# Optimization experiments

Hardware: AMD Instinct MI355X
Metric: run time of the kernel (lower is better)

## Reference

```python
"""Hybrid decoder trunk: 4 layers of an interleaved + parallel hybrid with Hymba-style meta tokens.

Even layers: RG-LRU (Griffin) and chunked gated linear attention (GLA) run as parallel head
groups behind one combined input projection and one output projection. Odd layers: multi-head
latent attention (DeepSeek-V3 MLA) with a decoupled rotary key. Every branch is gated
Mamba-block style by a SiLU path of its own width. Pre-RMSNorm, plain residual adds, final RMSNorm.

Inputs : x (BATCH, SEQ, D_MODEL) float32, positions (BATCH, SEQ) int32, learned parameters.
Output : (BATCH, SEQ, D_MODEL); the 16 prepended meta tokens are dropped.
"""
import jax, jax.numpy as jnp
from jax import lax
import numpy as np

D_MODEL = 1024
BATCH = 8
SEQ = 2048
DEPTH = 4

N_META = 16
EPS = 1e-6
RNN_WIDTH = D_MODEL
RNN_BLOCKS = 8
RNN_BLOCK = RNN_WIDTH // RNN_BLOCKS
CONV_WIDTH = 4
RGLRU_C = 8.0
GLA_HEADS = 4
GLA_DK = D_MODEL // 2 // GLA_HEADS
GLA_DV = D_MODEL // GLA_HEADS
GLA_GATE_RANK = 16
GLA_TAU = 16.0
GLA_CHUNK = 64
MLA_HEADS = 16
MLA_NOPE = 64
MLA_ROPE = 32
MLA_V = 64
MLA_Q_RANK = D_MODEL // 2
MLA_KV_RANK = D_MODEL // 4
ROPE_BASE = 10000.0
Q_BLOCK = 128

N_AB = (DEPTH + 1) // 2
N_C = DEPTH // 2

EVEN_SPLITS = (RNN_WIDTH, RNN_WIDTH, GLA_HEADS * GLA_DK, GLA_HEADS * GLA_DK,
               GLA_HEADS * GLA_DV, GLA_GATE_RANK, GLA_HEADS * GLA_DV)
EVEN_IN = sum(EVEN_SPLITS)
EVEN_MIX = RNN_WIDTH + GLA_HEADS * GLA_DV
ODD_SPLITS = (MLA_Q_RANK, MLA_KV_RANK, MLA_ROPE, MLA_HEADS * MLA_V)
ODD_IN = sum(ODD_SPLITS)
ODD_MIX = MLA_HEADS * MLA_V


def _split(t, sizes):
    idx = np.cumsum(sizes)[:-1].tolist()
    return jnp.split(t, idx, axis=-1)


def rmsnorm(x, g):
    xf = x.astype(jnp.float32)
    y = xf * lax.rsqrt(jnp.mean(xf * xf, axis=-1, keepdims=True) + EPS)
    return (y * g.astype(jnp.float32)).astype(x.dtype)


def apply_rope(x, cos, sin):
    xf = x.astype(jnp.float32)
    x1, x2 = jnp.split(xf, 2, axis=-1)
    return jnp.concatenate([x1 * cos - x2 * sin, x2 * cos + x1 * sin], axis=-1).astype(x.dtype)


def causal_conv(x, w, b):
    T = x.shape[1]
    xp = jnp.pad(x, ((0, 0), (CONV_WIDTH - 1, 0), (0, 0)))
    y = xp[:, 0:T] * w[0]
    for k in range(1, CONV_WIDTH):
        y = y + xp[:, k:k + T] * w[k]
    return y + b


def rglru(x, gate_a_w, gate_a_b, gate_x_w, gate_x_b, lam):
    B, T, _ = x.shape
    xf = x.astype(jnp.float32)
    xb = xf.reshape(B, T, RNN_BLOCKS, RNN_BLOCK)
    r = jax.nn.sigmoid(jnp.einsum('btgi,gij->btgj', xb, gate_a_w.astype(jnp.float32)).reshape(B, T, RNN_WIDTH)
                       + gate_a_b.astype(jnp.float32))
    i = jax.nn.sigmoid(jnp.einsum('btgi,gij->btgj', xb, gate_x_w.astype(jnp.float32)).reshape(B, T, RNN_WIDTH)
                       + gate_x_b.astype(jnp.float32))
    log_a = -RGLRU_C * r * jax.nn.softplus(-lam.astype(jnp.float32))
    a = jnp.exp(log_a)
    u = jnp.sqrt(-jnp.expm1(2.0 * log_a)) * (i * xf)

    def combine(e1, e2):
        a1, b1 = e1
        a2, b2 = e2
        return a1 * a2, a2 * b1 + b2

    _, h = lax.associative_scan(combine, (a, u), axis=1)
    return h.astype(x.dtype)


def gla_chunked(q, k, v, log_alpha):
    B, T, H, DK = q.shape
    DV = v.shape[-1]
    dtype = v.dtype
    pad = (-N_META) % GLA_CHUNK
    padf = lambda t: jnp.pad(t.astype(jnp.float32), ((0, 0), (pad, 0), (0, 0), (0, 0)))
    q, k, v, la = padf(q), padf(k), padf(v), padf(log_alpha)
    Tp = T + pad
    N = Tp // GLA_CHUNK

    def chunks(t):
        return t.reshape(B, N, GLA_CHUNK, H, t.shape[-1]).transpose(1, 0, 3, 2, 4)

    q, k, v, la = chunks(q), chunks(k), chunks(v), chunks(la)
    b = jnp.cumsum(la, axis=3)
    b_last = b[:, :, :, -1:, :]
    q_dec = q * jnp.exp(b)
    k_inv = k * jnp.exp(-b)
    k_end = k * jnp.exp(b_last - b)
    causal = jnp.tril(jnp.ones((GLA_CHUNK, GLA_CHUNK), dtype=bool))
    s = jnp.where(causal, jnp.einsum('nbhcd,nbhsd->nbhcs', q_dec, k_inv), 0.0)
    o_intra = jnp.einsum('nbhcs,nbhse->nbhce', s, v)

    def step(S, inp):
        qd, ke, vv, bl = inp
        o = jnp.einsum('bhcd,bhde->bhce', qd, S)
        S = jnp.exp(bl)[:, :, 0, :, None] * S + jnp.einsum('bhcd,bhce->bhde', ke, vv)
        return S, o

    S0 = jnp.zeros((B, H, DK, DV), jnp.float32)
    _, o_inter = lax.scan(step, S0, (q_dec, k_end, v, b_last))
    o = (o_intra + o_inter).transpose(1, 0, 3, 2, 4).reshape(B, Tp, H, DV)[:, pad:]
    return o.astype(dtype)


def ab_mixer(h, w_in, conv_w, conv_b, gate_a_w, gate_a_b, gate_x_w, gate_x_b, lam,
             alpha_w, alpha_b, gla_norm, w_out):
    B, T, _ = h.shape
    xa, ga, q, k, v, ad, gb = _split(h @ w_in, EVEN_SPLITS)
    ya = rglru(causal_conv(xa, conv_w, conv_b), gate_a_w, gate_a_b, gate_x_w, gate_x_b, lam)
    ya = ya * jax.nn.silu(ga)
    q = q.reshape(B, T, GLA_HEADS, GLA_DK) * (GLA_DK ** -0.5)
    k = k.reshape(B, T, GLA_HEADS, GLA_DK)
    v = v.reshape(B, T, GLA_HEADS, GLA_DV)
    log_alpha = jax.nn.log_sigmoid((ad @ alpha_w + alpha_b).astype(jnp.float32)) / GLA_TAU
    log_alpha = log_alpha.reshape(B, T, GLA_HEADS, GLA_DK)
    ob = rmsnorm(gla_chunked(q, k, v, log_alpha), gla_norm).reshape(B, T, GLA_HEADS * GLA_DV)
    ob = ob * jax.nn.silu(gb)
    return jnp.concatenate([ya, ob], axis=-1) @ w_out


def causal_mla_attention(q_nope, q_rope, k_nope, k_rope, v):
    T = q_nope.shape[1]
    Tp = -(-T // Q_BLOCK) * Q_BLOCK
    padt = lambda t: jnp.pad(t, ((0, 0), (0, Tp - T)) + ((0, 0),) * (t.ndim - 2))
    q_nope, q_rope, k_nope, k_rope, v = map(padt, (q_nope, q_rope, k_nope, k_rope, v))
    scale = (MLA_NOPE + MLA_ROPE) ** -0.5
    outs = []
    for n in range(Tp // Q_BLOCK):
        q0, q1 = n * Q_BLOCK, (n + 1) * Q_BLOCK
        s = (jnp.einsum('bqhd,bkhd->bhqk', q_nope[:, q0:q1], k_nope[:, :q1])
             + jnp.einsum('bqhr,bkr->bhqk', q_rope[:, q0:q1], k_rope[:, :q1]))
        s = s.astype(jnp.float32) * scale
        qi = jnp.arange(q0, q1)[:, None]
        ki = jnp.arange(q1)[None, :]
        s = jnp.where(ki <= qi, s, -jnp.inf)
        p = jax.nn.softmax(s, axis=-1).astype(v.dtype)
        outs.append(jnp.einsum('bhqk,bkhd->bqhd', p, v[:, :q1]))
    return jnp.concatenate(outs, axis=1)[:, :T]


def mla_mixer(h, w_in, q_norm, w_q_up, kv_norm, w_kv_up, w_out, cos, sin):
    B, T, _ = h.shape
    cq, ckv, k_rope, gate = _split(h @ w_in, ODD_SPLITS)
    q = (rmsnorm(cq, q_norm) @ w_q_up).reshape(B, T, MLA_HEADS, MLA_NOPE + MLA_ROPE)
    q_nope, q_rope = q[..., :MLA_NOPE], q[..., MLA_NOPE:]
    kv = (rmsnorm(ckv, kv_norm) @ w_kv_up).reshape(B, T, MLA_HEADS, MLA_NOPE + MLA_V)
    k_nope, v = kv[..., :MLA_NOPE], kv[..., MLA_NOPE:]
    q_rope = apply_rope(q_rope, cos[:, :, None, :], sin[:, :, None, :])
    k_rope = apply_rope(k_rope, cos, sin)
    o = causal_mla_attention(q_nope, q_rope, k_nope, k_rope, v).reshape(B, T, ODD_MIX)
    return (o * jax.nn.silu(gate)) @ w_out


def setup_inputs(seed: int = 0) -> dict:
    key = jax.random.key(seed)
    ks = iter(jax.random.split(key, 32))
    nrm = lambda shape, scale: jax.random.normal(next(ks), shape, jnp.float32) * scale
    u = jax.random.uniform(next(ks), (N_AB, RNN_WIDTH), jnp.float32, 0.9, 0.999)
    s = u ** (1.0 / RGLRU_C)
    lam = jnp.log(s) - jnp.log1p(-s)
    return {
        "x": nrm((BATCH, SEQ, D_MODEL), 1.0),
        "positions": jnp.broadcast_to(jnp.arange(SEQ, dtype=jnp.int32)[None], (BATCH, SEQ)),
        "meta_tokens": nrm((N_META, D_MODEL), 1.0),
        "ab_norm": 1.0 + nrm((N_AB, D_MODEL), 0.1),
        "ab_w_in": nrm((N_AB, D_MODEL, EVEN_IN), D_MODEL ** -0.5),
        "ab_conv_w": nrm((N_AB, CONV_WIDTH, RNN_WIDTH), CONV_WIDTH ** -0.5),
        "ab_conv_b": nrm((N_AB, RNN_WIDTH), 0.01),
        "ab_gate_a_w": nrm((N_AB, RNN_BLOCKS, RNN_BLOCK, RNN_BLOCK), RNN_BLOCK ** -0.5),
        "ab_gate_a_b": nrm((N_AB, RNN_WIDTH), 0.01),
        "ab_gate_x_w": nrm((N_AB, RNN_BLOCKS, RNN_BLOCK, RNN_BLOCK), RNN_BLOCK ** -0.5),
        "ab_gate_x_b": nrm((N_AB, RNN_WIDTH), 0.01),
        "ab_lru_lambda": lam,
        "ab_alpha_w": nrm((N_AB, GLA_GATE_RANK, GLA_HEADS * GLA_DK), GLA_GATE_RANK ** -0.5),
        "ab_alpha_b": nrm((N_AB, GLA_HEADS * GLA_DK), 0.1),
        "ab_gla_norm": 1.0 + nrm((N_AB, GLA_DV), 0.1),
        "ab_w_out": nrm((N_AB, EVEN_MIX, D_MODEL), EVEN_MIX ** -0.5),
        "c_norm": 1.0 + nrm((N_C, D_MODEL), 0.1),
        "c_w_in": nrm((N_C, D_MODEL, ODD_IN), D_MODEL ** -0.5),
        "c_q_norm": 1.0 + nrm((N_C, MLA_Q_RANK), 0.1),
        "c_w_q_up": nrm((N_C, MLA_Q_RANK, MLA_HEADS * (MLA_NOPE + MLA_ROPE)), MLA_Q_RANK ** -0.5),
        "c_kv_norm": 1.0 + nrm((N_C, MLA_KV_RANK), 0.1),
        "c_w_kv_up": nrm((N_C, MLA_KV_RANK, MLA_HEADS * (MLA_NOPE + MLA_V)), MLA_KV_RANK ** -0.5),
        "c_w_out": nrm((N_C, ODD_MIX, D_MODEL), ODD_MIX ** -0.5),
        "final_norm": 1.0 + nrm((D_MODEL,), 0.1),
    }


def reference(x, positions, meta_tokens, ab_norm, ab_w_in, ab_conv_w, ab_conv_b, ab_gate_a_w,
              ab_gate_a_b, ab_gate_x_w, ab_gate_x_b, ab_lru_lambda, ab_alpha_w, ab_alpha_b,
              ab_gla_norm, ab_w_out, c_norm, c_w_in, c_q_norm, c_w_q_up, c_kv_norm, c_w_kv_up,
              c_w_out, final_norm):
    B = x.shape[0]
    meta = jnp.broadcast_to(meta_tokens.astype(x.dtype)[None], (B, N_META, D_MODEL))
    h = jnp.concatenate([meta, x], axis=1)
    meta_pos = jnp.broadcast_to(jnp.arange(N_META, dtype=positions.dtype)[None], (B, N_META))
    pos = jnp.concatenate([meta_pos, positions + N_META], axis=1)
    inv_freq = ROPE_BASE ** (-jnp.arange(0, MLA_ROPE, 2, dtype=jnp.float32) / MLA_ROPE)
    ang = pos.astype(jnp.float32)[..., None] * inv_freq
    cos, sin = jnp.cos(ang), jnp.sin(ang)
    for layer in range(DEPTH):
        j = layer // 2
        if layer % 2 == 0:
            h = h + ab_mixer(rmsnorm(h, ab_norm[j]), ab_w_in[j], ab_conv_w[j], ab_conv_b[j],
                             ab_gate_a_w[j], ab_gate_a_b[j], ab_gate_x_w[j], ab_gate_x_b[j],
                             ab_lru_lambda[j], ab_alpha_w[j], ab_alpha_b[j], ab_gla_norm[j],
                             ab_w_out[j])
        else:
            h = h + mla_mixer(rmsnorm(h, c_norm[j]), c_w_in[j], c_q_norm[j], c_w_q_up[j],
                              c_kv_norm[j], c_w_kv_up[j], c_w_out[j], cos, sin)
    h = rmsnorm(h, final_norm)
    return h[:, N_META:]
```

## Files before the change

### kernel.hip

```cpp
#include <hip/hip_runtime.h>
#include <hip/hip_cooperative_groups.h>
#include <cstdio>
#include <cmath>
namespace cg = cooperative_groups;

typedef unsigned short bf16_t;
typedef short bf16x8 __attribute__((ext_vector_type(8)));
typedef float f32x4 __attribute__((ext_vector_type(4)));
typedef unsigned u32x4 __attribute__((ext_vector_type(4)));
typedef unsigned u32x2 __attribute__((ext_vector_type(2)));

constexpr int T_ = 2064;
constexpr int M_ = 8 * T_;
constexpr int TP_ = 2112;
constexpr float EPS_ = 1e-6f;
constexpr int SMEM_BYTES = 75776;
constexpr float QSCALE_MLA = 0.10206207261596575f * 1.4426950408889634f;

constexpr size_t W_PER_J = 11796480;
constexpr size_t W_IN_E = 0, W_OUT_E = 5373952, W_IN_O = 7471104, W_Q = 9437184, W_KV = 10223616, W_O = 10747904;

struct Params {
  const float* x; const int* positions; const float* meta;
  const float *ab_norm, *ab_w_in, *ab_conv_w, *ab_conv_b, *ab_gate_a_w, *ab_gate_a_b, *ab_gate_x_w, *ab_gate_x_b,
// ... 86 lines not shown
    XcdBarrier b; b.bar = bar; b.x = xb_xcc_id(); b.st = st;
    if (threadIdx.x == 0) (void)xb_add(&bar[XB_XCNT(b.x)], 1u);
    return b;
}
__device__ __forceinline__ void xcd_barrier_complete(unsigned* bar, unsigned x, unsigned& nloc, unsigned& nx) {
    const unsigned G = gridDim.x * gridDim.y * gridDim.z;
    unsigned sum, cnt, mine, sp = 0u;
    for (;;) {
        sum = 0u; cnt = 0u; mine = 0u;
#pragma unroll
        for (unsigned j = 0; j < 16; ++j) { const unsigned c = xb_ld(&bar[XB_XCNT(j)]); sum += c; cnt += (c > 0u) ? 1u : 0u; mine = (j == x) ? c : mine; }
        if (sum == G) break;
        __builtin_amdgcn_s_sleep(1);
        if ((++sp & 255u) == 0u) { if (xb_ld(&bar[XB_TMO])) break; if (sp > XB_SPIN_CAP) { atomicAdd(&bar[XB_TMO], 1u); break; } }
    }
    nloc = mine > 0u ? mine : 1u; nx = cnt > 0u ? cnt : 1u;
}
__device__ __forceinline__ void xcd_barrier(const XcdBarrier& b) {
    asm volatile("s_waitcnt vmcnt(0)" ::: "memory");
    __syncthreads();
    if (threadIdx.x == 0) {
        unsigned* bar = b.bar;
        __builtin_amdgcn_s_waitcnt(0);
        unsigned nloc = b.st[0], nx = b.st[1];
        if (nloc == 0u) { xcd_barrier_complete(bar, b.x, nloc, nx); b.st[0] = nloc; b.st[1] = nx; }
        const unsigned old = xb_add(&bar[XB_XSUB(b.x)], 1u);
        const unsigned gen = old / nloc;
        if (old + 1u == (gen + 1u) * nloc) {
            __builtin_amdgcn_fence(__ATOMIC_RELEASE, "agent");
            asm volatile("s_waitcnt vmcnt(0)" ::: "memory");
            const unsigned og = xb_add(&bar[XB_TOP], 1u);
            const unsigned tg = og / nx;
            if (og + 1u == (tg + 1u) * nx) xb_add(&bar[XB_TOPGEN], 1u);
            else XB_SPIN(xb_ld(&bar[XB_TOPGEN]) == tg, bar);
            __builtin_amdgcn_fence(__ATOMIC_ACQUIRE, "agent");
            xb_add(&bar[XB_XGEN(b.x)], 1u);
            asm volatile("s_waitcnt vmcnt(0)" ::: "memory");
        } else {
            XB_SPIN(xb_ld(&bar[XB_XGEN(b.x)]) == gen, bar);
            __builtin_amdgcn_fence(__ATOMIC_ACQUIRE, "agent");
            asm volatile("s_waitcnt vmcnt(0)" ::: "memory");
        }
    }
    __syncthreads();
}


__device__ __forceinline__ int map_even_in(int n) { return n < 4096 ? n : (n < 5120 ? n + 16 : (n < 5136 ? n - 1024 : -1)); }
__device__ __forceinline__ int map_odd_in(int n) { return n < 768 ? n : (n < 1792 ? n + 32 : (n < 1824 ? n - 1024 : -1)); }

__device__ __forceinline__ void convert_tile(const float* __restrict__ src, int K, int Nsrc, bf16_t* __restrict__ dst,
                                             int kind, const float* __restrict__ g, int tile) {
  float* tl = (float*)smem;
  const int nkt = K >> 6;
  const int ntile = tile / nkt, ktile = tile - ntile * nkt;
  const int n0 = ntile * 64, k0 = ktile * 64;
  const int tid = opaque_tid();
  const int nl = tid & 63, kq = tid >> 6;
  const int n = n0 + nl;
  const int sc = kind == 0 ? map_even_in(n) : (kind == 1 ? map_odd_in(n) : n);
  float cs = 1.f;
  if (kind == 0 && n >= 2048 && n < 2560) cs = 0.08838834764831845f;
  if (kind == 2) cs = QSCALE_MLA;
#pragma unroll
  for (int i = 0; i < 16; ++i) {
    const int kl = kq + 4 * i;
    float v = 0.f;
    if (sc >= 0) {
      v = src[(size_t)(k0 + kl) * Nsrc + sc] * cs;
      if (g) v *= g[k0 + kl];
    }
    tl[kl * 65 + nl] = v;
  }
  __syncthreads();
#pragma unroll
  for (int i = 0; i < 2; ++i) {
    const int c = tid + 256 * i;
    const int nl2 = c >> 3, kc = c & 7;
    float v[8];
#pragma unroll
    for (int jj = 0; jj < 8; ++jj) v[jj] = tl[(kc * 8 + jj) * 65 + nl2];
    u32x4 pk;
    pk.x = cvt_pk_bf16(v[0], v[1]); pk.y = cvt_pk_bf16(v[2], v[3]); pk.z = cvt_pk_bf16(v[4], v[5]); pk.w = cvt_pk_bf16(v[6], v[7]);
    *(u32x4*)(dst + (size_t)(n0 + nl2) * K + k0 + kc * 8) = pk;
  }
  __syncthreads();
}

__device__ __forceinline__ void phase_prologue(const Params& p, const WS& ws) {
  for (int id = opaque_bid(); id < 5760; id += gridDim.x) {
    const int j = id / 2880; int r = id - j * 2880;
    bf16_t* wb = ws.W + (size_t)j * W_PER_J;
    if (r < 1312) convert_tile(p.ab_w_in + (size_t)j * 1024 * 5136, 1024, 5136, wb + W_IN_E, 0, p.ab_norm + j * 1024, r);
    else if ((r -= 1312) < 512) convert_tile(p.ab_w_out + (size_t)j * 2048 * 1024, 2048, 1024, wb + W_OUT_E, 3, nullptr, r);
    else if ((r -= 512) < 480) convert_tile(p.c_w_in + (size_t)j * 1024 * 1824, 1024, 1824, wb + W_IN_O, 1, p.c_norm + j * 1024, r);
    else if ((r -= 480) < 192) convert_tile(p.c_w_q_up + (size_t)j * 512 * 1536, 512, 1536, wb + W_Q, 2, p.c_q_norm + j * 512, r);
    else if ((r -= 192) < 128) convert_tile(p.c_w_kv_up + (size_t)j * 256 * 2048, 256, 2048, wb + W_KV, 3, p.c_kv_norm + j * 256, r);
    else { r -= 128; convert_tile(p.c_w_out + (size_t)j * 1024 * 1024, 1024, 1024, wb + W_O, 3, nullptr, r); }
  }
  const size_t gtid = (size_t)opaque_bid() * 256 + opaque_tid(), gsz = (size_t)gridDim.x * 256;
  for (size_t idx0 = gtid; idx0 < (size_t)M_ * 256; idx0 += 4 * gsz) {
    float4 v4[4];
#pragma unroll
    for (int q = 0; q < 4; ++q) {
      const size_t idx = idx0 + q * gsz;
      v4[q] = make_float4(0.f, 0.f, 0.f, 0.f);
      if (idx < (size_t)M_ * 256) {
        const int row = (int)(idx >> 8), c4 = (int)(idx & 255);
        const int b = row / T_, t = row - b * T_;
        const float* src = t < 16 ? p.meta + (size_t)t * 1024 : p.x + ((size_t)b * 2048 + (t - 16)) * 1024;
        v4[q] = *(const float4*)(src + c4 * 4);
      }
    }
#pragma unroll
    for (int q = 0; q < 4; ++q) {
      const size_t idx = idx0 + q * gsz;
      if (idx < (size_t)M_ * 256) {
        const float4 v = v4[q];
        u32x2 hi; hi.x = cvt_pk_bf16(v.x, v.y); hi.y = cvt_pk_bf16(v.z, v.w);
        u32x2 lo; lo.x = cvt_pk_bf16(v.x - bflo(hi.x), v.y - bfhi(hi.x)); lo.y = cvt_pk_bf16(v.z - bflo(hi.y), v.w - bfhi(hi.y));
        *(u32x2*)(ws.HHI + idx * 4) = hi;
        *(u32x2*)(ws.HLO + idx * 4) = lo;
      }
    }
  }
  for (size_t idx = gtid; idx < (size_t)M_ * 16; idx += gsz) {
    const int row = (int)(idx >> 4), i = (int)(idx & 15);
    const int b = row / T_, t = row - b * T_;
    const int pos = t < 16 ? t : p.positions[b * 2048 + (t - 16)] + 16;
    const float angf = (float)pos * p.inv_freq[i];
    const double rev = (double)angf * 0.15915494309189533577;
    const float fr = (float)(rev - rint(rev));
    ws.ROPE[idx] = make_float2(__builtin_amdgcn_cosf(fr), __builtin_amdgcn_sinf(fr));
  }
}

#ifndef REP_GEMM
#define REP_GEMM 1
#endif
#ifndef REP_ATTN
#define REP_ATTN 1
#endif
#ifndef REP_E2
#define REP_E2 1
#endif
enum { EPI_E1 = 0, EPI_O1 = 1, EPI_Q = 2, EPI_KV = 3, EPI_RES = 4 };

template <int EPI>
__device__ __forceinline__ void gemm_epilogue(const WS& ws, const f32x4 (&acc)[4][4], const float (&rs)[4], int tok0, int n0,
                                              int wm, int wn, int lr, int lq, bool dry) {
  const int tokw = tok0 + wn * 64 + lr;
// ... 348 lines not shown
  for (int ii = 0; ii < 32; ++ii) {
    const int row = half * 32 + ii;
    float xv = abias;
#pragma unroll
    for (int r4 = 0; r4 < 4; ++r4) {
      const float4 a4 = *(const float4*)(ADs + row * 16 + r4 * 4);
      xv += a4.x * aw[r4 * 4] + a4.y * aw[r4 * 4 + 1] + a4.z * aw[r4 * 4 + 2] + a4.w * aw[r4 * 4 + 3];
    }
    float la = (fminf(xv, 0.f) - __logf(1.f + __expf(-fabsf(xv)))) * 0.0625f;
    if (tbase + row < 0) la = 0.f;
    run += la;
    cs[ii] = run;
  }
  HT[half * 128 + d] = run;
  __syncthreads();
  const float off = half ? HT[d] : 0.f;
  const float blast = HT[d] + HT[128 + d];
#pragma unroll
  for (int ii = 0; ii < 32; ++ii) {
    const int row = half * 32 + ii;
    const float bb = cs[ii] + off;
    const float eb = __expf(bb), ebi = __expf(-bb);
    Qs[row * 136 + d] = f2bf(bf2f(Qs[row * 136 + d]) * eb);
    Ks[row * 136 + d] = f2bf(bf2f(Ks[row * 136 + d]) * ebi);
  }
  if (half == 0) ws.BL[(size_t)((b * 4 + hd) * 33 + c) * 128 + d] = __expf(blast);
  __syncthreads();
#pragma unroll
  for (int i = 0; i < 4; ++i) {
    const int ci = tid + 256 * i; const int row = ci >> 4, ch = ci & 15; const int t = tbase + row;
    if (t >= 0) {
      *(u32x4*)(ws.Q + (size_t)(b * T_ + t) * 512 + hd * 128 + ch * 8) = *(const u32x4*)(Qs + row * 136 + ch * 8);
      *(u32x4*)(ws.K + (size_t)(b * T_ + t) * 512 + hd * 128 + ch * 8) = *(const u32x4*)(Ks + row * 136 + ch * 8);
    }
  }
  __syncthreads();
}

__device__ __forceinline__ void gla_unit(const Params& p, const WS& ws, int u, bool dry = false) {
  const int sl = u & 7; const int bh = u >> 3; const int hd = bh & 3, b = bh >> 2;
  bf16_t* QDs = (bf16_t*)smem;
  bf16_t* KIs = QDs + 64 * 136;
  bf16_t* KIT = KIs + 64 * 136;
  bf16_t* VTs = KIT + 128 * 72;
  bf16_t* STs = VTs + 32 * 72;
  bf16_t* Ps = STs + 32 * 136;
  const int tid = opaque_tid(), lane = tid & 63, w = tid >> 6, lr = lane & 15, lq = lane >> 4;
  for (int i = tid; i < 32 * 136 / 2; i += 256) ((unsigned*)STs)[i] = 0u;
  f32x4 sacc[2][2];
#pragma unroll
  for (int a = 0; a < 2; ++a)
#pragma unroll
    for (int bb = 0; bb < 2; ++bb) sacc[a][bb] = (f32x4){0.f, 0.f, 0.f, 0.f};
  u32x4 qr[4], kr[4], vr;
  float ebl[2];
  const float* BLp = ws.BL + (size_t)((b * 4 + hd) * 33) * 128;
  auto prefetch = [&](int c) {
    const int tbase = 64 * c - 48;
#pragma unroll
    for (int i = 0; i < 4; ++i) {
      const int ci = tid + 256 * i; const int row = ci >> 4, ch = ci & 15; const int t = tbase + row;
      qr[i] = (u32x4){0, 0, 0, 0}; kr[i] = (u32x4){0, 0, 0, 0};
      if (t >= 0) {
        qr[i] = *(const u32x4*)(ws.Q + (size_t)(b * T_ + t) * 512 + hd * 128 + ch * 8);
        kr[i] = *(const u32x4*)(ws.K + (size_t)(b * T_ + t) * 512 + hd * 128 + ch * 8);
      }
    }
    {
      const int row = tid >> 2, ch = tid & 3; const int t = tbase + row;
      vr = (u32x4){0, 0, 0, 0};
      if (t >= 0) vr = *(const u32x4*)(ws.V + (size_t)(b * T_ + t) * 1024 + hd * 256 + sl * 32 + ch * 8);
    }
    ebl[0] = BLp[c * 128 + 16 * (2 * w) + lr];
    ebl[1] = BLp[c * 128 + 16 * (2 * w + 1) + lr];
  };
  prefetch(0);
#pragma unroll 1
  for (int c = 0; c < 33; ++c) {
#pragma unroll
    for (int i = 0; i < 4; ++i) {
      const int ci = tid + 256 * i; const int row = ci >> 4, ch = ci & 15;
      *(u32x4*)(QDs + row * 136 + ch * 8) = qr[i];
      *(u32x4*)(KIs + row * 136 + ch * 8) = kr[i];
      const unsigned kk[4] = {kr[i].x, kr[i].y, kr[i].z, kr[i].w};
#pragma unroll
      for (int e = 0; e < 4; ++e) {
        KIT[(ch * 8 + 2 * e) * 72 + (row ^ ((ch & 7) << 3))] = (bf16_t)(kk[e] & 0xffffu);
        KIT[(ch * 8 + 2 * e + 1) * 72 + (row ^ ((ch & 7) << 3))] = (bf16_t)(kk[e] >> 16);
      }
    }
    {
      const int row = tid >> 2, ch = tid & 3;
      const unsigned vv[4] = {vr.x, vr.y, vr.z, vr.w};
#pragma unroll
      for (int e = 0; e < 4; ++e) {
        VTs[(ch * 8 + 2 * e) * 72 + (row ^ (ch << 3))] = (bf16_t)(vv[e] & 0xffffu);
        VTs[(ch * 8 + 2 * e + 1) * 72 + (row ^ (ch << 3))] = (bf16_t)(vv[e] >> 16);
      }
    }
    const float eb0 = ebl[0], eb1 = ebl[1];
    __syncthreads();
    if (c + 1 < 33) prefetch(c + 1);
    bf16x8 xq[4];
#pragma unroll
    for (int ks = 0; ks < 4; ++ks) xq[ks] = *(const bf16x8*)(QDs + (16 * w + lr) * 136 + 32 * ks + 8 * lq);
    const int irow = 16 * w + lr;
#pragma unroll
    for (int mt = 0; mt < 4; ++mt) {
      u32x2 pk = (u32x2){0u, 0u};
      if (mt <= w) {
        f32x4 a = (f32x4){0.f, 0.f, 0.f, 0.f};
#pragma unroll
        for (int ks = 0; ks < 4; ++ks) {
          const bf16x8 kf = *(const bf16x8*)(KIs + (16 * mt + lr) * 136 + 32 * ks + 8 * lq);
          a = MFMA16(kf, xq[ks], a);
        }
        const int ip = 16 * mt + 4 * lq;
        const float v0 = (ip + 0 <= irow) ? a[0] : 0.f, v1 = (ip + 1 <= irow) ? a[1] : 0.f;
        const float v2 = (ip + 2 <= irow) ? a[2] : 0.f, v3 = (ip + 3 <= irow) ? a[3] : 0.f;
        pk.x = cvt_pk_bf16(v0, v1); pk.y = cvt_pk_bf16(v2, v3);
      }
      *(u32x2*)(Ps + irow * 72 + 16 * mt + 4 * lq) = pk;
    }
    __syncthreads();
    f32x4 oacc[2];
    oacc[0] = (f32x4){0.f, 0.f, 0.f, 0.f}; oacc[1] = (f32x4){0.f, 0.f, 0.f, 0.f};
#pragma unroll
    for (int ks = 0; ks < 2; ++ks) {
      if (2 * ks <= w) {
        const bf16x8 pb = *(const bf16x8*)(Ps + irow * 72 + 32 * ks + 8 * lq);
#pragma unroll
        for (int mt = 0; mt < 2; ++mt) {
          const bf16x8 vf = *(const bf16x8*)(VTs + (16 * mt + lr) * 72 + (((4 * ks + lq) ^ (((16 * mt + lr) >> 3) & 3)) << 3));
          oacc[mt] = MFMA16(vf, pb, oacc[mt]);
        }
      }
    }
#pragma unroll
    for (int ks = 0; ks < 4; ++ks)
#pragma unroll
      for (int mt = 0; mt < 2; ++mt) {
        const bf16x8 sf = *(const bf16x8*)(STs + (16 * mt + lr) * 136 + 32 * ks + 8 * lq);
        oacc[mt] = MFMA16(sf, xq[ks], oacc[mt]);
      }
    {
      const int t = 64 * c - 48 + irow;
      float sq = 0.f;
#pragma unroll
      for (int mt = 0; mt < 2; ++mt) sq += oacc[mt][0] * oacc[mt][0] + oacc[mt][1] * oacc[mt][1] + oacc[mt][2] * oacc[mt][2] + oacc[mt][3] * oacc[mt][3];
      sq += __shfl_xor(sq, 16); sq += __shfl_xor(sq, 32);
      if (t >= 0 && !dry) {
        const size_t row = (size_t)(b * T_ + t);
#pragma unroll
        for (int mt = 0; mt < 2; ++mt) {
          u32x2 pk; pk.x = cvt_pk_bf16(oacc[mt][0], oacc[mt][1]); pk.y = cvt_pk_bf16(oacc[mt][2], oacc[mt][3]);
          *(u32x2*)(ws.V + row * 1024 + hd * 256 + sl * 32 + 16 * mt + 4 * lq) = pk;
        }
        if (lq == 0) ws.SSQ[row * 32 + hd * 8 + sl] = sq;
      }
    }
    __syncthreads();
#pragma unroll
    for (int ntl = 0; ntl < 2; ++ntl) {
#pragma unroll
      for (int ks = 0; ks < 2; ++ks) {
        const bf16x8 kf = *(const bf16x8*)(KIT + (16 * (2 * w + ntl) + lr) * 72 + (((4 * ks + lq) ^ (((16 * (2 * w + ntl) + lr) >> 3) & 7)) << 3));
#pragma unroll
        for (int mt = 0; mt < 2; ++mt) {
          const bf16x8 vf = *(const bf16x8*)(VTs + (16 * mt + lr) * 72 + (((4 * ks + lq) ^ (((16 * mt + lr) >> 3) & 3)) << 3));
          sacc[mt][ntl] = MFMA16(vf, kf, sacc[mt][ntl]);
        }
      }
      const float e = ntl ? eb1 : eb0;
#pragma unroll
      for (int mt = 0; mt < 2; ++mt) {
        sacc[mt][ntl] = sacc[mt][ntl] * e;
#pragma unroll
        for (int jj = 0; jj < 4; ++jj) STs[(16 * mt + 4 * lq + jj) * 136 + 16 * (2 * w + ntl) + lr] = f2bf(sacc[mt][ntl][jj]);
      }
    }
    __syncthreads();
  }
}

__device__ __forceinline__ void rglru_unit(const Params& p, const WS& ws, int j, int u, bool dry = false) {
  const int jq = u & 3, g = (u >> 2) & 7, b = u >> 5;
  bf16_t* XC = (bf16_t*)smem;
  bf16_t* WG = XC + 64 * 136;
  float* AUa = (float*)(smem + 34816);
  float* AUu = AUa + 64 * 33;
  float* SEGA = AUu + 64 * 33;
  float* SEGH = SEGA + 256;
  float* CARRY = SEGH + 256;
  const int tid = opaque_tid(), lane = tid & 63, w = tid >> 6, lr = lane & 15, lq = lane >> 4;
#pragma unroll 4
  for (int i = 0; i < 32; ++i) {
    const int e = tid + 256 * i;
    const int gate = e >> 12, k = (e >> 5) & 127, n = e & 31;
    const float* gw = gate ? p.ab_gate_x_w : p.ab_gate_a_w;
    WG[(gate * 32 + n) * 136 + k] = f2bf(gw[((size_t)(j * 8 + g) * 128 + k) * 128 + 32 * jq + n]);
  }
  if (tid < 32) CARRY[tid] = 0.f;
  const int cc = tid & 15, rb = 4 * (tid >> 4);
  float cw[4][8], cb[8];
#pragma unroll
  for (int e = 0; e < 8; ++e) {
    cb[e] = p.ab_conv_b[j * 1024 + 128 * g + 8 * cc + e];
#pragma unroll
    for (int k = 0; k < 4; ++k) cw[k][e] = p.ab_conv_w[(size_t)(j * 4 + k) * 1024 + 128 * g + 8 * cc + e];
  }
  float ba[2][4], bx[2][4], sp[2][4];
#pragma unroll
  for (int mt = 0; mt < 2; ++mt)
#pragma unroll
    for (int jj = 0; jj < 4; ++jj) {
      const int ch = j * 1024 + 128 * g + 32 * jq + 16 * mt + 4 * lq + jj;
      ba[mt][jj] = p.ab_gate_a_b[ch]; bx[mt][jj] = p.ab_gate_x_b[ch];
      sp[mt][jj] = 8.f * log1pf(__expf(-p.ab_lam[ch]));
    }
  const int sc = tid & 31, ssg = tid >> 5;
  u32x4 xin[7];
  bf16_t gav[8];
  auto prefetch = [&](int tile) {
    const int t0 = 64 * tile;
#pragma unroll
    for (int m = 0; m < 7; ++m) {
      const int tt = t0 + rb - 3 + m;
      xin[m] = (u32x4){0, 0, 0, 0};
      if (tt >= 0 && tt < T_) xin[m] = *(const u32x4*)(ws.XA + (size_t)(b * T_ + tt) * 1024 + 128 * g + 8 * cc);
    }
#pragma unroll
    for (int i = 0; i < 8; ++i) {
      const int t = t0 + 8 * ssg + i;
      gav[i] = 0;
      if (t < T_) gav[i] = ws.GA[(size_t)(b * T_ + t) * 1024 + 128 * g + 32 * jq + sc];
    }
  };
  prefetch(0);
  __syncthreads();
#pragma unroll 1
  for (int tile = 0; tile < 33; ++tile) {
    const int t0 = 64 * tile;
#pragma unroll
    for (int r = 0; r < 4; ++r) {
      float y[8];
#pragma unroll
      for (int e = 0; e < 8; ++e) y[e] = cb[e];
#pragma unroll
      for (int k = 0; k < 4; ++k) {
        const u32x4 xv = xin[r + k];
        y[0] += cw[k][0] * bflo(xv.x); y[1] += cw[k][1] * bfhi(xv.x);
        y[2] += cw[k][2] * bflo(xv.y); y[3] += cw[k][3] * bfhi(xv.y);
        y[4] += cw[k][4] * bflo(xv.z); y[5] += cw[k][5] * bfhi(xv.z);
        y[6] += cw[k][6] * bflo(xv.w); y[7] += cw[k][7] * bfhi(xv.w);
      }
      u32x4 pk; pk.x = cvt_pk_bf16(y[0], y[1]); pk.y = cvt_pk_bf16(y[2], y[3]); pk.z = cvt_pk_bf16(y[4], y[5]); pk.w = cvt_pk_bf16(y[6], y[7]);
      *(u32x4*)(XC + (rb + r) * 136 + 8 * cc) = pk;
    }
    float gcur[8];
#pragma unroll
    for (int i = 0; i < 8; ++i) gcur[i] = bf2f(gav[i]);
    __syncthreads();
    if (tile + 1 < 33) prefetch(tile + 1);
    {
      f32x4 ga_[2][2];
#pragma unroll
      for (int a = 0; a < 2; ++a)
#pragma unroll
        for (int bb = 0; bb < 2; ++bb) ga_[a][bb] = (f32x4){0.f, 0.f, 0.f, 0.f};
#pragma unroll
      for (int ks = 0; ks < 4; ++ks) {
        const bf16x8 xf = *(const bf16x8*)(XC + (16 * w + lr) * 136 + 32 * ks + 8 * lq);
#pragma unroll
        for (int gate = 0; gate < 2; ++gate)
#pragma unroll
          for (int mt = 0; mt < 2; ++mt) {
            const bf16x8 wf = *(const bf16x8*)(WG + (gate * 32 + 16 * mt + lr) * 136 + 32 * ks + 8 * lq);
            ga_[gate][mt] = MFMA16(wf, xf, ga_[gate][mt]);
          }
      }
      const int tok = 16 * w + lr;
#pragma unroll
      for (int mt = 0; mt < 2; ++mt)
#pragma unroll
        for (int jj = 0; jj < 4; ++jj) {
          const int n = 16 * mt + 4 * lq + jj;
          const float xcv = bf2f(XC[tok * 136 + 32 * jq + n]);
          const float r = sigmoidf_(ga_[0][mt][jj] + ba[mt][jj]);
          const float ig = sigmoidf_(ga_[1][mt][jj] + bx[mt][jj]);
          const float la = -r * sp[mt][jj];
          const float a = __expf(la);
          const float x2 = 2.f * la;
          const float om = x2 > -0.02f ? -x2 * (1.f + 0.5f * x2 * (1.f + x2 * (1.f / 3.f))) : 1.f - a * a;
          const float mult = sqrtf(fmaxf(om, 0.f));
          AUa[tok * 33 + n] = a;
          AUu[tok * 33 + n] = mult * ig * xcv;
        }
    }
    __syncthreads();
    {
      float A = 1.f, Hh = 0.f;
#pragma unroll
      for (int i = 0; i < 8; ++i) {
        const float a = AUa[(8 * ssg + i) * 33 + sc], uu = AUu[(8 * ssg + i) * 33 + sc];
        Hh = a * Hh + uu; A *= a;
      }
      SEGA[ssg * 32 + sc] = A; SEGH[ssg * 32 + sc] = Hh;
    }
    __syncthreads();
    float hin = CARRY[sc];
#pragma unroll
    for (int s2 = 0; s2 < 7; ++s2)
      if (s2 < ssg) hin = SEGA[s2 * 32 + sc] * hin + SEGH[s2 * 32 + sc];
    __syncthreads();
    {
      float h = hin;
#pragma unroll
      for (int i = 0; i < 8; ++i) {
        const float a = AUa[(8 * ssg + i) * 33 + sc], uu = AUu[(8 * ssg + i) * 33 + sc];
        h = a * h + uu;
        const int t = t0 + 8 * ssg + i;
        if (t < T_ && !dry) ws.GA[(size_t)(b * T_ + t) * 1024 + 128 * g + 32 * jq + sc] = f2bf(h * siluf_(gcur[i]));
      }
      if (ssg == 7) CARRY[sc] = h;
    }
  }
  __syncthreads();
}

__device__ __forceinline__ void phase_gla_norm(const Params& p, const WS& ws, int j) {
  const size_t gtid = (size_t)opaque_bid() * 256 + opaque_tid(), gsz = (size_t)gridDim.x * 256;
  const float* gn = p.ab_gla_norm + j * 256;
#pragma unroll 4
  for (size_t idx = gtid; idx < (size_t)M_ * 128; idx += gsz) {
    const size_t row = idx >> 7; const int c8 = (int)(idx & 127); const int hd = c8 >> 5; const int dv = (c8 & 31) * 8;
    const float4 s0 = *(const float4*)(ws.SSQ + row * 32 + hd * 8), s1 = *(const float4*)(ws.SSQ + row * 32 + hd * 8 + 4);
    const float ssum = (s0.x + s0.y + s0.z + s0.w) + (s1.x + s1.y + s1.z + s1.w);
    const float rstd = rsqrtf(ssum * (1.f / 256.f) + EPS_);
    const u32x4 ov = *(const u32x4*)(ws.V + row * 1024 + c8 * 8);
    const u32x4 gv = *(const u32x4*)(ws.GB + row * 1024 + c8 * 8);
    const float4 g0 = *(const float4*)(gn + dv), g1 = *(const float4*)(gn + dv + 4);
    float o[8] = {bflo(ov.x), bfhi(ov.x), bflo(ov.y), bfhi(ov.y), bflo(ov.z), bfhi(ov.z), bflo(ov.w), bfhi(ov.w)};
    const float gg[8] = {bflo(gv.x), bfhi(gv.x), bflo(gv.y), bfhi(gv.y), bflo(gv.z), bfhi(gv.z), bflo(gv.w), bfhi(gv.w)};
    const float nn[8] = {g0.x, g0.y, g0.z, g0.w, g1.x, g1.y, g1.z, g1.w};
#pragma unroll
    for (int e = 0; e < 8; ++e) o[e] = o[e] * rstd * nn[e] * siluf_(gg[e]);
    u32x4 pk; pk.x = cvt_pk_bf16(o[0], o[1]); pk.y = cvt_pk_bf16(o[2], o[3]); pk.z = cvt_pk_bf16(o[4], o[5]); pk.w = cvt_pk_bf16(o[6], o[7]);
    *(u32x4*)(ws.V + row * 1024 + c8 * 8) = pk;
  }
}

__device__ __forceinline__ void attn_unit(const WS& ws, int u, bool dry = false) {
  const int qb = 16 - (u >> 7); const int bh = u & 127; const int hd = bh & 15, b = bh >> 4;
  bf16_t* Kt = (bf16_t*)smem;
  bf16_t* Vl = Kt + 2 * 64 * 104;
  const int tid = opaque_tid(), lane = tid & 63, w = tid >> 6, lr = lane & 15, lq = lane >> 4;
  const int q0 = 128 * qb;
  int nkt = 2 * qb + 2; if (nkt > 33) nkt = 33;
  bf16x8 xq[2][3];
  int qi[2];
#pragma unroll
  for (int nt = 0; nt < 2; ++nt) {
    qi[nt] = q0 + 32 * w + 16 * nt + lr;
    const int qc = qi[nt] < T_ ? qi[nt] : T_ - 1;
#pragma unroll
    for (int ks = 0; ks < 2; ++ks)
      xq[nt][ks] = *(const bf16x8*)(ws.QB + (size_t)(b * T_ + qc) * 1536 + hd * 96 + 32 * ks + 8 * lq);
    {
      const u32x4 raw = *(const u32x4*)(ws.QB + (size_t)(b * T_ + qc) * 1536 + hd * 96 + 64 + 8 * lq);
      u32x4 oth;
      oth.x = __shfl_xor(raw.x, 32); oth.y = __shfl_xor(raw.y, 32); oth.z = __shfl_xor(raw.z, 32); oth.w = __shfl_xor(raw.w, 32);
      const float sgn = lq < 2 ? -1.f : 1.f;
      const float2* rp = ws.ROPE + (size_t)(b * T_ + qc) * 16 + 8 * (lq & 1);
      const unsigned rw[4] = {raw.x, raw.y, raw.z, raw.w}, ow[4] = {oth.x, oth.y, oth.z, oth.w};
      unsigned res[4];
#pragma unroll
      for (int e = 0; e < 4; ++e) {
        const float2 c0 = rp[2 * e], c1 = rp[2 * e + 1];
// ... 83 lines not shown
      mrun[nt] = mnew;
      float ps = 0.f;
#pragma unroll
      for (int mt = 0; mt < 4; ++mt)
#pragma unroll
        for (int jj = 0; jj < 4; ++jj) { const float pv = __builtin_amdgcn_exp2f(s[mt][nt][jj] - mnew); s[mt][nt][jj] = pv; ps += pv; }
      lsum[nt] = lsum[nt] * alpha + ps;
#pragma unroll
      for (int mt = 0; mt < 4; ++mt) oacc[mt][nt] = oacc[mt][nt] * alpha;
#pragma unroll
      for (int ks = 0; ks < 2; ++ks) {
        u32x4 pk;
        pk.x = cvt_pk_bf16(s[2 * ks][nt][0], s[2 * ks][nt][1]); pk.y = cvt_pk_bf16(s[2 * ks][nt][2], s[2 * ks][nt][3]);
        pk.z = cvt_pk_bf16(s[2 * ks + 1][nt][0], s[2 * ks + 1][nt][1]); pk.w = cvt_pk_bf16(s[2 * ks + 1][nt][2], s[2 * ks + 1][nt][3]);
        pf[nt][ks] = as_bf16x8(pk);
      }
    }
#pragma unroll
    for (int mt = 0; mt < 4; ++mt)
#pragma unroll
      for (int ks = 0; ks < 2; ++ks) {
        const u32x2 lo = *(const u32x2*)(Vb + (16 * mt + lr) * 72 + 32 * ks + 4 * lq);
        const u32x2 hi = *(const u32x2*)(Vb + (16 * mt + lr) * 72 + 32 * ks + 16 + 4 * lq);
        const bf16x8 vf = as_bf16x8((u32x4){lo.x, lo.y, hi.x, hi.y});
        oacc[mt][0] = MFMA16(vf, pf[0][ks], oacc[mt][0]);
        oacc[mt][1] = MFMA16(vf, pf[1][ks], oacc[mt][1]);
      }
    if (kt + 1 < nkt) stores(buf ^ 1);
    __syncthreads();
  }
#pragma unroll
  for (int nt = 0; nt < 2; ++nt) {
    float l = lsum[nt];
    l += __shfl_xor(l, 16); l += __shfl_xor(l, 32);
    const float inv = 1.f / l;
    if (qi[nt] < T_) {
      const size_t row = (size_t)(b * T_ + qi[nt]);
#pragma unroll
      for (int mt = 0; mt < 4; ++mt) {
        const u32x2 gv = *(const u32x2*)(ws.GATE + row * 1024 + hd * 64 + 16 * mt + 4 * lq);
        const float o0 = oacc[mt][nt][0] * inv * siluf_(bflo(gv.x)), o1 = oacc[mt][nt][1] * inv * siluf_(bfhi(gv.x));
        const float o2 = oacc[mt][nt][2] * inv * siluf_(bflo(gv.y)), o3 = oacc[mt][nt][3] * inv * siluf_(bfhi(gv.y));
        u32x2 pk; pk.x = cvt_pk_bf16(o0, o1); pk.y = cvt_pk_bf16(o2, o3);
        if (!dry) *(u32x2*)(ws.QB + row * 1536 + hd * 96 + 16 * mt + 4 * lq) = pk;
      }
    }
  }
}

__device__ __forceinline__ void phase_final(const Params& p, const WS& ws) {
  const int tidf = opaque_tid();
  const int lane = tidf & 63;
  const int gw = opaque_bid() * 4 + (tidf >> 6), nw = gridDim.x * 4;
  for (int r = gw; r < 8 * 2048; r += nw) {
    const int b = r >> 11, s = r & 2047;
    const size_t hoff = (size_t)(b * T_ + 16 + s) * 1024;
    float4 v[4];
    float ssum = 0.f;
#pragma unroll
    for (int i = 0; i < 4; ++i) {
      const u32x2 hi = *(const u32x2*)(ws.HHI + hoff + i * 256 + lane * 4), lo = *(const u32x2*)(ws.HLO + hoff + i * 256 + lane * 4);
      v[i] = make_float4(bflo(hi.x) + bflo(lo.x), bfhi(hi.x) + bfhi(lo.x), bflo(hi.y) + bflo(lo.y), bfhi(hi.y) + bfhi(lo.y));
      ssum += v[i].x * v[i].x + v[i].y * v[i].y + v[i].z * v[i].z + v[i].w * v[i].w;
    }
#pragma unroll
    for (int o = 1; o < 64; o <<= 1) ssum += __shfl_xor(ssum, o);
    const float rstd = rsqrtf(ssum * (1.f / 1024.f) + EPS_);
#pragma unroll
    for (int i = 0; i < 4; ++i) {
      const float4 g = *(const float4*)(p.final_norm + i * 256 + lane * 4);
      float4 o; o.x = v[i].x * rstd * g.x; o.y = v[i].y * rstd * g.y; o.z = v[i].z * rstd * g.z; o.w = v[i].w * rstd * g.w;
      *(float4*)(p.out + (size_t)r * 1024 + i * 256 + lane * 4) = o;
    }
  }
}

__global__ void __launch_bounds__(256, 2) fwd_megakernel(Params p) {
  cg::grid_group grid = cg::this_grid();
  if (p.inv_freq[0] < 0.f) grid.sync();
  volatile LAS unsigned* xst = (volatile LAS unsigned*)(smem + SMEM_BYTES);
  if (threadIdx.x == 0) { xst[0] = 0u; xst[1] = 0u; xst[2] = 0u; xst[3] = 0u; }
  __syncthreads();
  const XcdBarrier xb = xcd_barrier_post((unsigned*)(p.ws + BAR_OFF), xst);
  {
    const WS ws = make_ws(p);
    phase_prologue(p, ws);
  }
  xcd_barrier(xb);
#pragma unroll 1
  for (int layer = 0; layer < 4; ++layer) {
    const int j = layer >> 1;
    if ((layer & 1) == 0) {
      {
        const WS ws = make_ws(p);
        const bf16_t* wb = ws.W + (size_t)j * W_PER_J;
#pragma unroll 1
        for (int rep = 0; rep < REP_GEMM; ++rep)
          gemm_stream<true, EPI_E1>(ws, ws.HHI, nullptr, 1024, 1 << 30, 64, wb + W_IN_E, 1024, 1.f / 1024.f, 41, 129 * 41, xcd_bid(opaque_bid()), false);
      }
      xcd_barrier(xb);
      {
        const WS ws = make_ws(p);
#pragma unroll 1
        for (int u = opaque_bid(); u < 8 * 4 * 33; u += gridDim.x) gla_decay_unit(p, ws, j, u);
      }
      xcd_barrier(xb);
      {
#pragma unroll 1
        for (int rep = 0; rep < REP_E2; ++rep)
#pragma unroll 1
        for (int u = opaque_bid(); u < 512; u += gridDim.x) {
          if (u & 1) { const WS ws = make_ws(p); rglru_unit(p, ws, j, u >> 1, rep < REP_E2 - 1); }
          else { const WS ws = make_ws(p); gla_unit(p, ws, u >> 1, rep < REP_E2 - 1); }
        }
      }
      xcd_barrier(xb);
      {
        const WS ws = make_ws(p);
        phase_gla_norm(p, ws, j);
      }
      xcd_barrier(xb);
      {
        const WS ws = make_ws(p);
        const bf16_t* wb = ws.W + (size_t)j * W_PER_J;
#pragma unroll 1
        for (int rep = 0; rep < REP_GEMM; ++rep)
          gemm_stream<false, EPI_RES>(ws, ws.GA, ws.V, 1024, 16, 64, wb + W_OUT_E, 2048, 0.f, 8, 129 * 8, xcd_bid(opaque_bid()), rep < REP_GEMM - 1);
      }
      xcd_barrier(xb);
    } else {
      {
        const WS ws = make_ws(p);
        const bf16_t* wb = ws.W + (size_t)j * W_PER_J;
#pragma unroll 1
        for (int rep = 0; rep < REP_GEMM; ++rep)
          gemm_stream<true, EPI_O1>(ws, ws.HHI, nullptr, 1024, 1 << 30, 64, wb + W_IN_O, 1024, 1.f / 1024.f, 15, 129 * 15, xcd_bid(opaque_bid()), false);
      }
      xcd_barrier(xb);
      {
        const WS ws = make_ws(p);
        const bf16_t* wb = ws.W + (size_t)j * W_PER_J;
#pragma unroll 1
        for (int rep = 0; rep < REP_GEMM; ++rep) {
          gemm_stream<true, EPI_Q>(ws, ws.CQ, nullptr, 512, 1 << 30, 64, wb + W_Q, 512, 1.f / 512.f, 12, 129 * 12, xcd_bid(opaque_bid()), false);
          gemm_stream<true, EPI_KV>(ws, ws.CKV, nullptr, 256, 1 << 30, 64, wb + W_KV, 256, 1.f / 256.f, 16, 129 * 16, xcd_bid((opaque_bid() + (int)(gridDim.x >> 1)) % (int)gridDim.x), false);
        }
      }
      xcd_barrier(xb);
      {
        const WS ws = make_ws(p);
#pragma unroll 1
        for (int rep = 0; rep < REP_ATTN; ++rep)
#pragma unroll 1
        for (int r = 0, b0 = opaque_bid(); r * (int)gridDim.x < 17 * 128; ++r) {
          const int u = r * (int)gridDim.x + ((r & 1) ? (int)gridDim.x - 1 - b0 : b0);
          if (u < 17 * 128) attn_unit(ws, u, rep < REP_ATTN - 1);
          __syncthreads();
        }
      }
      xcd_barrier(xb);
      {
        const WS ws = make_ws(p);
        const bf16_t* wb = ws.W + (size_t)j * W_PER_J;
#pragma unroll 1
        for (int rep = 0; rep < REP_GEMM; ++rep)
          gemm_stream<false, EPI_RES>(ws, ws.QB, nullptr, 1536, 1 << 30, 96, wb + W_O, 1024, 0.f, 8, 129 * 8, xcd_bid(opaque_bid()), rep < REP_GEMM - 1);
// ... 40 lines not shown
```

Baseline: 2.645 ms.

## Double-buffer GLA/RG-LRU chunk prefetch, enlarge weight convert tiles, reorder unit dispatch

The GLA and RG-LRU chunk loops now prefetch two chunks ahead using alternating A/B register sets, so global loads get a full extra iteration of latency hiding. Weight conversion tiles grow from 64x64 to 64x128, with all 32 loads issued before the scaling and LDS stores, which halves the tile count and raises memory-level parallelism. Other changes: work units are dispatched as all GLA first and then all RG-LRU instead of interleaved, sqrtf becomes the hardware builtin, and the final norm loop is unrolled by two. The extra prefetch registers may raise register pressure and lower occupancy.

```diff
diff --git a/kernel.hip b/kernel.hip
--- a/kernel.hip
+++ b/kernel.hip
@@ -162,9 +162,9 @@
 __device__ __forceinline__ void convert_tile(const float* __restrict__ src, int K, int Nsrc, bf16_t* __restrict__ dst,
                                              int kind, const float* __restrict__ g, int tile) {
   float* tl = (float*)smem;
-  const int nkt = K >> 6;
+  const int nkt = K >> 7;
   const int ntile = tile / nkt, ktile = tile - ntile * nkt;
-  const int n0 = ntile * 64, k0 = ktile * 64;
+  const int n0 = ntile * 64, k0 = ktile * 128;
   const int tid = opaque_tid();
   const int nl = tid & 63, kq = tid >> 6;
   const int n = n0 + nl;
@@ -172,41 +172,45 @@
   float cs = 1.f;
   if (kind == 0 && n >= 2048 && n < 2560) cs = 0.08838834764831845f;
   if (kind == 2) cs = QSCALE_MLA;
-#pragma unroll
-  for (int i = 0; i < 16; ++i) {
+  float v[32];
+#pragma unroll
+  for (int i = 0; i < 32; ++i) {
     const int kl = kq + 4 * i;
-    float v = 0.f;
-    if (sc >= 0) {
-      v = src[(size_t)(k0 + kl) * Nsrc + sc] * cs;
-      if (g) v *= g[k0 + kl];
-    }
-    tl[kl * 65 + nl] = v;
+    v[i] = 0.f;
+    if (sc >= 0) v[i] = src[(size_t)(k0 + kl) * Nsrc + sc];
+  }
+#pragma unroll
+  for (int i = 0; i < 32; ++i) {
+    const int kl = kq + 4 * i;
+    float t = v[i] * cs;
+    if (g) t *= g[k0 + kl];
+    tl[kl * 65 + nl] = t;
   }
   __syncthreads();
 #pragma unroll
-  for (int i = 0; i < 2; ++i) {
+  for (int i = 0; i < 4; ++i) {
     const int c = tid + 256 * i;
-    const int nl2 = c >> 3, kc = c & 7;
-    float v[8];
-#pragma unroll
-    for (int jj = 0; jj < 8; ++jj) v[jj] = tl[(kc * 8 + jj) * 65 + nl2];
+    const int nl2 = c >> 4, kc = c & 15;
+    float t[8];
+#pragma unroll
+    for (int jj = 0; jj < 8; ++jj) t[jj] = tl[(kc * 8 + jj) * 65 + nl2];
     u32x4 pk;
-    pk.x = cvt_pk_bf16(v[0], v[1]); pk.y = cvt_pk_bf16(v[2], v[3]); pk.z = cvt_pk_bf16(v[4], v[5]); pk.w = cvt_pk_bf16(v[6], v[7]);
+    pk.x = cvt_pk_bf16(t[0], t[1]); pk.y = cvt_pk_bf16(t[2], t[3]); pk.z = cvt_pk_bf16(t[4], t[5]); pk.w = cvt_pk_bf16(t[6], t[7]);
     *(u32x4*)(dst + (size_t)(n0 + nl2) * K + k0 + kc * 8) = pk;
   }
   __syncthreads();
 }
 
 __device__ __forceinline__ void phase_prologue(const Params& p, const WS& ws) {
-  for (int id = opaque_bid(); id < 5760; id += gridDim.x) {
-    const int j = id / 2880; int r = id - j * 2880;
+  for (int id = opaque_bid(); id < 2880; id += gridDim.x) {
+    const int j = id / 1440; int r = id - j * 1440;
     bf16_t* wb = ws.W + (size_t)j * W_PER_J;
-    if (r < 1312) convert_tile(p.ab_w_in + (size_t)j * 1024 * 5136, 1024, 5136, wb + W_IN_E, 0, p.ab_norm + j * 1024, r);
-    else if ((r -= 1312) < 512) convert_tile(p.ab_w_out + (size_t)j * 2048 * 1024, 2048, 1024, wb + W_OUT_E, 3, nullptr, r);
-    else if ((r -= 512) < 480) convert_tile(p.c_w_in + (size_t)j * 1024 * 1824, 1024, 1824, wb + W_IN_O, 1, p.c_norm + j * 1024, r);
-    else if ((r -= 480) < 192) convert_tile(p.c_w_q_up + (size_t)j * 512 * 1536, 512, 1536, wb + W_Q, 2, p.c_q_norm + j * 512, r);
-    else if ((r -= 192) < 128) convert_tile(p.c_w_kv_up + (size_t)j * 256 * 2048, 256, 2048, wb + W_KV, 3, p.c_kv_norm + j * 256, r);
-    else { r -= 128; convert_tile(p.c_w_out + (size_t)j * 1024 * 1024, 1024, 1024, wb + W_O, 3, nullptr, r); }
+    if (r < 656) convert_tile(p.ab_w_in + (size_t)j * 1024 * 5136, 1024, 5136, wb + W_IN_E, 0, p.ab_norm + j * 1024, r);
+    else if ((r -= 656) < 256) convert_tile(p.ab_w_out + (size_t)j * 2048 * 1024, 2048, 1024, wb + W_OUT_E, 3, nullptr, r);
+    else if ((r -= 256) < 240) convert_tile(p.c_w_in + (size_t)j * 1024 * 1824, 1024, 1824, wb + W_IN_O, 1, p.c_norm + j * 1024, r);
+    else if ((r -= 240) < 96) convert_tile(p.c_w_q_up + (size_t)j * 512 * 1536, 512, 1536, wb + W_Q, 2, p.c_q_norm + j * 512, r);
+    else if ((r -= 96) < 64) convert_tile(p.c_w_kv_up + (size_t)j * 256 * 2048, 256, 2048, wb + W_KV, 3, p.c_kv_norm + j * 256, r);
+    else { r -= 64; convert_tile(p.c_w_out + (size_t)j * 1024 * 1024, 1024, 1024, wb + W_O, 3, nullptr, r); }
   }
   const size_t gtid = (size_t)opaque_bid() * 256 + opaque_tid(), gsz = (size_t)gridDim.x * 256;
   for (size_t idx0 = gtid; idx0 < (size_t)M_ * 256; idx0 += 4 * gsz) {
@@ -661,10 +665,10 @@
   for (int a = 0; a < 2; ++a)
 #pragma unroll
     for (int bb = 0; bb < 2; ++bb) sacc[a][bb] = (f32x4){0.f, 0.f, 0.f, 0.f};
-  u32x4 qr[4], kr[4], vr;
-  float ebl[2];
+  u32x4 qrA[4], krA[4], vrA, qrB[4], krB[4], vrB;
+  float eblA[2], eblB[2];
   const float* BLp = ws.BL + (size_t)((b * 4 + hd) * 33) * 128;
-  auto prefetch = [&](int c) {
+  auto prefetch = [&](int c, u32x4 (&qr)[4], u32x4 (&kr)[4], u32x4& vr, float (&ebl)[2]) {
     const int tbase = 64 * c - 48;
 #pragma unroll
     for (int i = 0; i < 4; ++i) {
@@ -683,9 +687,9 @@
     ebl[0] = BLp[c * 128 + 16 * (2 * w) + lr];
     ebl[1] = BLp[c * 128 + 16 * (2 * w + 1) + lr];
   };
-  prefetch(0);
-#pragma unroll 1
-  for (int c = 0; c < 33; ++c) {
+  prefetch(0, qrA, krA, vrA, eblA);
+  prefetch(1, qrB, krB, vrB, eblB);
+  auto body = [&](int c, u32x4 (&qr)[4], u32x4 (&kr)[4], u32x4& vr, float (&ebl)[2]) {
 #pragma unroll
     for (int i = 0; i < 4; ++i) {
       const int ci = tid + 256 * i; const int row = ci >> 4, ch = ci & 15;
@@ -709,7 +713,7 @@
     }
     const float eb0 = ebl[0], eb1 = ebl[1];
     __syncthreads();
-    if (c + 1 < 33) prefetch(c + 1);
+    if (c + 2 < 33) prefetch(c + 2, qr, kr, vr, ebl);
     bf16x8 xq[4];
 #pragma unroll
     for (int ks = 0; ks < 4; ++ks) xq[ks] = *(const bf16x8*)(QDs + (16 * w + lr) * 136 + 32 * ks + 8 * lq);
@@ -789,6 +793,11 @@
       }
     }
     __syncthreads();
+  };
+#pragma unroll 1
+  for (int c = 0; c < 33; c += 2) {
+    body(c, qrA, krA, vrA, eblA);
+    if (c + 1 < 33) body(c + 1, qrB, krB, vrB, eblB);
   }
 }
 
@@ -828,9 +837,9 @@
       sp[mt][jj] = 8.f * log1pf(__expf(-p.ab_lam[ch]));
     }
   const int sc = tid & 31, ssg = tid >> 5;
-  u32x4 xin[7];
-  bf16_t gav[8];
-  auto prefetch = [&](int tile) {
+  u32x4 xinA[7], xinB[7];
+  bf16_t gavA[8], gavB[8];
+  auto prefetch = [&](int tile, u32x4 (&xin)[7], bf16_t (&gav)[8]) {
     const int t0 = 64 * tile;
 #pragma unroll
     for (int m = 0; m < 7; ++m) {
@@ -845,10 +854,10 @@
       if (t < T_) gav[i] = ws.GA[(size_t)(b * T_ + t) * 1024 + 128 * g + 32 * jq + sc];
     }
   };
-  prefetch(0);
+  prefetch(0, xinA, gavA);
+  prefetch(1, xinB, gavB);
   __syncthreads();
-#pragma unroll 1
-  for (int tile = 0; tile < 33; ++tile) {
+  auto body = [&](int tile, u32x4 (&xin)[7], bf16_t (&gav)[8]) {
     const int t0 = 64 * tile;
 #pragma unroll
     for (int r = 0; r < 4; ++r) {
@@ -870,7 +879,7 @@
 #pragma unroll
     for (int i = 0; i < 8; ++i) gcur[i] = bf2f(gav[i]);
     __syncthreads();
-    if (tile + 1 < 33) prefetch(tile + 1);
+    if (tile + 2 < 33) prefetch(tile + 2, xin, gav);
     {
       f32x4 ga_[2][2];
 #pragma unroll
@@ -901,7 +910,7 @@
           const float a = __expf(la);
           const float x2 = 2.f * la;
           const float om = x2 > -0.02f ? -x2 * (1.f + 0.5f * x2 * (1.f + x2 * (1.f / 3.f))) : 1.f - a * a;
-          const float mult = sqrtf(fmaxf(om, 0.f));
+          const float mult = __builtin_amdgcn_sqrtf(fmaxf(om, 0.f));
           AUa[tok * 33 + n] = a;
           AUu[tok * 33 + n] = mult * ig * xcv;
         }
@@ -933,6 +942,11 @@
       }
       if (ssg == 7) CARRY[sc] = h;
     }
+  };
+#pragma unroll 1
+  for (int tile = 0; tile < 33; tile += 2) {
+    body(tile, xinA, gavA);
+    if (tile + 1 < 33) body(tile + 1, xinB, gavB);
   }
   __syncthreads();
 }
@@ -1122,6 +1136,7 @@
   const int tidf = opaque_tid();
   const int lane = tidf & 63;
   const int gw = opaque_bid() * 4 + (tidf >> 6), nw = gridDim.x * 4;
+#pragma unroll 2
   for (int r = gw; r < 8 * 2048; r += nw) {
     const int b = r >> 11, s = r & 2047;
     const size_t hoff = (size_t)(b * T_ + 16 + s) * 1024;
@@ -1180,8 +1195,8 @@
         for (int rep = 0; rep < REP_E2; ++rep)
 #pragma unroll 1
         for (int u = opaque_bid(); u < 512; u += gridDim.x) {
-          if (u & 1) { const WS ws = make_ws(p); rglru_unit(p, ws, j, u >> 1, rep < REP_E2 - 1); }
-          else { const WS ws = make_ws(p); gla_unit(p, ws, u >> 1, rep < REP_E2 - 1); }
+          if (u >= 256) { const WS ws = make_ws(p); rglru_unit(p, ws, j, u - 256, rep < REP_E2 - 1); }
+          else { const WS ws = make_ws(p); gla_unit(p, ws, u, rep < REP_E2 - 1); }
         }
       }
       xcd_barrier(xb);
```

New measurement: 2.593 ms. About the same (-2.0%).
